# Kernel tuning notes

Hardware: AMD Instinct MI355X
Metric: run time of the kernel (lower is better)

## Reference

```python
import jax, jax.numpy as jnp
from jax import lax
import numpy as np

D_MODEL = 1024
BATCH = 8
SEQ = 2048
DEPTH = 4
DEC_BATCH = 128
DEC_SEQ = 4

A_HEADS = 4
A_DK = D_MODEL // A_HEADS
A_DV = D_MODEL // A_HEADS
A_WIDTH = A_HEADS * A_DV
A_CHUNK = 128
B_WIDTH = D_MODEL
B_GROUPS = 4
B_CHUNK = 128
C_WIDTH = D_MODEL
C_BLOCKS = 8
C_BLK = C_WIDTH // C_BLOCKS
CONV_W = 4
LRU_C = 8.0
N_BRANCH = 3
ALPHA = float((2 * DEPTH) ** 0.25)
BETA = float((8 * DEPTH) ** -0.25)
LN_EPS = 1e-5
IN_WIDTH = 5 * A_WIDTH + 2 * A_HEADS + 3 * B_WIDTH + 2 * C_WIDTH + N_BRANCH * D_MODEL
F_OFF = 5 * A_WIDTH + A_HEADS


def _split_points():
    sizes = (A_WIDTH,) * 5 + (A_HEADS,) * 2 + (B_WIDTH,) * 3 + (C_WIDTH,) * 2 + (D_MODEL,) * N_BRANCH
    return [int(s) for s in np.cumsum(sizes)[:-1]]


def layer_norm(x, g, b):
    xf = x.astype(jnp.float32)
    mu = xf.mean(-1, keepdims=True)
    var = jnp.mean(jnp.square(xf - mu), -1, keepdims=True)
    return ((xf - mu) * lax.rsqrt(var + LN_EPS) * g.astype(jnp.float32) + b.astype(jnp.float32)).astype(x.dtype)


def head_norm(h, g):
    mu = h.mean(-1, keepdims=True)
    var = jnp.mean(jnp.square(h - mu), -1, keepdims=True)
    y = (h - mu) * lax.rsqrt(var + LN_EPS) * g.reshape(A_HEADS, A_DV).astype(jnp.float32)
    return y.reshape(h.shape[0], h.shape[1], A_WIDTH)


def mlstm_chunk(carry, inp):
    c0, n0, m0 = carry
    q, k, v, it, lf = inp
    L = q.shape[2]
    b = jnp.cumsum(lf, axis=-1)
    g = it - b
    m = b + jnp.maximum(m0[..., None], lax.cummax(g, axis=2))
    causal = jnp.tril(jnp.ones((L, L), dtype=bool))
    logd = b[..., :, None] + g[..., None, :] - m[..., :, None]
    dmat = jnp.exp(jnp.where(causal, logd, -jnp.inf))
    s = jnp.einsum('bhtd,bhsd->bhts', q, k) * dmat
    inter = jnp.exp(b + m0[..., None] - m)
    num = inter[..., None] * jnp.einsum('bhtd,bhde->bhte', q, c0) + jnp.einsum('bhts,bhse->bhte', s, v)
    den = inter * jnp.einsum('bhtd,bhd->bht', q, n0) + s.sum(-1)
    h = num / jnp.maximum(jnp.abs(den), jnp.exp(-m))[..., None]
    m_new = m[..., -1]
    w = jnp.exp(b[..., -1:] + g - m_new[..., None])
    decay = jnp.exp(b[..., -1] + m0 - m_new)
    c_new = decay[..., None, None] * c0 + jnp.einsum('bhs,bhsd,bhse->bhde', w, k, v)
    n_new = decay[..., None] * n0 + jnp.einsum('bhs,bhsd->bhd', w, k)
    return (c_new, n_new, m_new), h


def mlstm_seq(q, k, v, it, lf, c0, n0, m0):
    bsz, T = q.shape[0], q.shape[1]
    L = min(A_CHUNK, T)
    nch = T // L

    def to_chunks(a):
        a = jnp.swapaxes(a, 1, 2)
        a = a.reshape(a.shape[:2] + (nch, L) + a.shape[3:])
        return jnp.moveaxis(a, 2, 0)

    (c, n, m), h = lax.scan(mlstm_chunk, (c0, n0, m0),
                            (to_chunks(q), to_chunks(k), to_chunks(v), to_chunks(it), to_chunks(lf)))
    h = jnp.moveaxis(h, 0, 2).reshape(bsz, A_HEADS, T, A_DV)
    return jnp.swapaxes(h, 1, 2), c, n, m


def chunk_spatial_gate(u, v, ws, bs):
    bsz, T, _ = v.shape
    Tp = -(-T // B_CHUNK) * B_CHUNK
    vp = jnp.pad(v, ((0, 0), (0, Tp - T), (0, 0)))
    vc = vp.reshape(bsz, Tp // B_CHUNK, B_CHUNK, B_GROUPS, B_WIDTH // B_GROUPS)
    wm = ws * jnp.tril(jnp.ones((B_CHUNK, B_CHUNK), ws.dtype))
    mixed = jnp.einsum('gts,bnsgc->bntgc', wm, vc) + bs.T[None, None, :, :, None]
    mixed = mixed.reshape(bsz, Tp, B_WIDTH)[:, :T]
    return u * mixed


def causal_conv(x, buf, w, b):
    T = x.shape[1]
    xp = jnp.concatenate([buf.astype(x.dtype), x], axis=1)
    y = b + w[0] * xp[:, 0:T]
    for j in range(1, CONV_W):
        y = y + w[j] * xp[:, j:j + T]
    return y, xp[:, -(CONV_W - 1):]


def rg_lru(x, h0, wa, ba, wx, bx, lam, reset_first):
    bsz, T, _ = x.shape
    xf = x.astype(jnp.float32)
    xb = xf.reshape(bsz, T, C_BLOCKS, C_BLK)
    r = jax.nn.sigmoid(jnp.einsum('btni,nij->btnj', xb, wa.astype(jnp.float32)).reshape(bsz, T, C_WIDTH) + ba)
    i = jax.nn.sigmoid(jnp.einsum('btni,nij->btnj', xb, wx.astype(jnp.float32)).reshape(bsz, T, C_WIDTH) + bx)
    log_a = LRU_C * r * jax.nn.log_sigmoid(lam.astype(jnp.float32))
    a = jnp.exp(log_a)
    mult = jnp.sqrt(-jnp.expm1(2.0 * log_a))
    if reset_first:
        mult = mult.at[:, 0].set(1.0)
    bterm = mult * i * xf
    if h0 is not None:
        bterm = bterm.at[:, 0].add(a[:, 0] * h0.astype(jnp.float32))

    def combine(lhs, rhs):
        a1, b1 = lhs
        a2, b2 = rhs
        return a1 * a2, a2 * b1 + b2

    _, h = lax.associative_scan(combine, (a, bterm), axis=1)
    return h, h[:, -1]


def mixer_layer(x, p, c0, n0, m0, conv_buf, h0, reset_first):
    bsz, T, _ = x.shape
    proj = jnp.einsum('btd,de->bte', x, p['w_in']) + p['b_in']
    (q, k, v_a, o_a, z_a, i_pre, f_pre, u_b, v_b, z_b, x_c, z_c,
     g_a, g_b, g_c) = jnp.split(proj, _split_points(), axis=-1)
    f32 = jnp.float32
    qh = q.astype(f32).reshape(bsz, T, A_HEADS, A_DK)
    kh = k.astype(f32).reshape(bsz, T, A_HEADS, A_DK) * (A_DK ** -0.5)
    vh = v_a.astype(f32).reshape(bsz, T, A_HEADS, A_DV)
    it = i_pre.astype(f32)
    lf = jax.nn.log_sigmoid(f_pre.astype(f32))
    h_a, c_new, n_new, m_new = mlstm_seq(qh, kh, vh, it, lf, c0, n0, m0)
    h_a = jax.nn.sigmoid(o_a.astype(f32)).reshape(bsz, T, A_HEADS, A_DV) * h_a
    y_a = (head_norm(h_a, p['mlstm_norm_g']) * jax.nn.silu(z_a.astype(f32))).astype(x.dtype)
    vn = layer_norm(v_b, p['gmlp_ln_g'], p['gmlp_ln_b'])
    y_b = chunk_spatial_gate(u_b, vn, p['gmlp_ws'], p['gmlp_bs']) * jax.nn.silu(z_b)
    xc, conv_new = causal_conv(x_c, conv_buf, p['lru_conv_w'], p['lru_conv_b'])
    h_c, h_last = rg_lru(xc, h0, p['lru_wa'], p['lru_ba'], p['lru_wx'], p['lru_bx'], p['lru_lambda'], reset_first)
    y_c = (h_c * jax.nn.silu(z_c.astype(f32))).astype(x.dtype)
    merged = (jax.nn.sigmoid(g_a) * (y_a @ p['w_proj_a'])
              + jax.nn.sigmoid(g_b) * (y_b @ p['w_proj_b'])
              + jax.nn.sigmoid(g_c) * (y_c @ p['w_proj_c']))
    out = merged @ p['w_out']
    x_new = layer_norm(ALPHA * x + out, p['ln_g'], p['ln_b'])
    return x_new, c_new, n_new, m_new, conv_new, h_last, vn


def setup_inputs(seed: int = 0) -> dict:
    key = jax.random.key(seed)
    ks = jax.random.split(key, 32)
    f32 = jnp.float32
    nrm = lambda k, shape, s: jax.random.normal(k, shape, f32) * s
    b_in = nrm(ks[8], (DEPTH, IN_WIDTH), 0.01)
    f_bias = jnp.linspace(3.0, 6.0, A_HEADS, dtype=f32)[None, :] + nrm(ks[9], (DEPTH, A_HEADS), 0.01)
    b_in = b_in.at[:, F_OFF:F_OFF + A_HEADS].set(f_bias)
    u = jax.random.uniform(ks[10], (DEPTH, C_WIDTH), f32, 0.9, 0.999)
    s = u ** (1.0 / LRU_C)
    lam = jnp.log(s) - jnp.log1p(-s)
    return {
        'x_prompt': nrm(ks[0], (BATCH, SEQ, D_MODEL), 1.0),
        'x_sample': nrm(ks[1], (DEC_BATCH, DEC_SEQ, D_MODEL), 1.0),
        'state_mlstm_c': nrm(ks[2], (DEPTH, DEC_BATCH, A_HEADS, A_DK, A_DV), 0.1),
        'state_mlstm_n': nrm(ks[3], (DEPTH, DEC_BATCH, A_HEADS, A_DK), 0.5),
        'state_mlstm_m': nrm(ks[4], (DEPTH, DEC_BATCH, A_HEADS), 1.0),
        'state_lru_conv': nrm(ks[5], (DEPTH, DEC_BATCH, CONV_W - 1, C_WIDTH), 1.0),
        'state_lru_h': nrm(ks[6], (DEPTH, DEC_BATCH, C_WIDTH), 0.5),
        'w_in': nrm(ks[7], (DEPTH, D_MODEL, IN_WIDTH), D_MODEL ** -0.5),
        'b_in': b_in,
        'mlstm_norm_g': 1.0 + nrm(ks[11], (DEPTH, A_WIDTH), 0.01),
        'gmlp_ln_g': 1.0 + nrm(ks[12], (DEPTH, B_WIDTH), 0.01),
        'gmlp_ln_b': nrm(ks[13], (DEPTH, B_WIDTH), 0.01),
        'gmlp_ws': nrm(ks[14], (DEPTH, B_GROUPS, B_CHUNK, B_CHUNK), 0.5 * B_CHUNK ** -0.5),
        'gmlp_bs': 1.0 + nrm(ks[15], (DEPTH, B_GROUPS, B_CHUNK), 0.01),
        'lru_conv_w': nrm(ks[16], (DEPTH, CONV_W, C_WIDTH), CONV_W ** -0.5),
        'lru_conv_b': nrm(ks[17], (DEPTH, C_WIDTH), 0.01),
        'lru_wa': nrm(ks[18], (DEPTH, C_BLOCKS, C_BLK, C_BLK), C_BLK ** -0.5),
        'lru_ba': nrm(ks[19], (DEPTH, C_WIDTH), 0.01),
        'lru_wx': nrm(ks[20], (DEPTH, C_BLOCKS, C_BLK, C_BLK), C_BLK ** -0.5),
        'lru_bx': nrm(ks[21], (DEPTH, C_WIDTH), 0.01),
        'lru_lambda': lam,
        'w_proj_a': nrm(ks[22], (DEPTH, A_WIDTH, D_MODEL), BETA * A_WIDTH ** -0.5),
        'w_proj_b': nrm(ks[23], (DEPTH, B_WIDTH, D_MODEL), BETA * B_WIDTH ** -0.5),
        'w_proj_c': nrm(ks[24], (DEPTH, C_WIDTH, D_MODEL), BETA * C_WIDTH ** -0.5),
        'w_out': nrm(ks[25], (DEPTH, D_MODEL, D_MODEL), BETA * D_MODEL ** -0.5),
        'ln_g': 1.0 + nrm(ks[26], (DEPTH, D_MODEL), 0.01),
        'ln_b': nrm(ks[27], (DEPTH, D_MODEL), 0.01),
    }


def reference(x_prompt, x_sample, state_mlstm_c, state_mlstm_n, state_mlstm_m, state_lru_conv, state_lru_h,
              w_in, b_in, mlstm_norm_g, gmlp_ln_g, gmlp_ln_b, gmlp_ws, gmlp_bs, lru_conv_w, lru_conv_b,
              lru_wa, lru_ba, lru_wx, lru_bx, lru_lambda, w_proj_a, w_proj_b, w_proj_c, w_out, ln_g, ln_b):
    f32 = jnp.float32
    bp = x_prompt.shape[0]
    xp, xs = x_prompt, x_sample
    cp_l, np_l, mp_l, convp_l, hp_l = [], [], [], [], []
    cs_l, ns_l, ms_l, convs_l, hs_l, vs_l = [], [], [], [], [], []
    for l in range(DEPTH):
        p = {'w_in': w_in[l], 'b_in': b_in[l], 'mlstm_norm_g': mlstm_norm_g[l],
             'gmlp_ln_g': gmlp_ln_g[l], 'gmlp_ln_b': gmlp_ln_b[l], 'gmlp_ws': gmlp_ws[l], 'gmlp_bs': gmlp_bs[l],
             'lru_conv_w': lru_conv_w[l], 'lru_conv_b': lru_conv_b[l], 'lru_wa': lru_wa[l], 'lru_ba': lru_ba[l],
             'lru_wx': lru_wx[l], 'lru_bx': lru_bx[l], 'lru_lambda': lru_lambda[l],
             'w_proj_a': w_proj_a[l], 'w_proj_b': w_proj_b[l], 'w_proj_c': w_proj_c[l],
             'w_out': w_out[l], 'ln_g': ln_g[l], 'ln_b': ln_b[l]}
        xp, c, n, m, conv, h, _ = mixer_layer(
            xp, p,
            jnp.zeros((bp, A_HEADS, A_DK, A_DV), f32), jnp.zeros((bp, A_HEADS, A_DK), f32),
            jnp.zeros((bp, A_HEADS), f32), jnp.zeros((bp, CONV_W - 1, C_WIDTH), xp.dtype), None, True)
        cp_l.append(c); np_l.append(n); mp_l.append(m); convp_l.append(conv); hp_l.append(h)
        xs, c, n, m, conv, h, vn = mixer_layer(
            xs, p,
            state_mlstm_c[l].astype(f32), state_mlstm_n[l].astype(f32), state_mlstm_m[l].astype(f32),
            state_lru_conv[l], state_lru_h[l], False)
# ... rest of the reference not shown
```

## Files before the change

### kernel.hip

```cpp
#include <hip/hip_runtime.h>
#include <hip/hip_cooperative_groups.h>
#include <cstdio>
#include <cstdint>
namespace cg = cooperative_groups;

typedef unsigned short bf16_t;
typedef short bf16x8 __attribute__((ext_vector_type(8)));
typedef short s16x4 __attribute__((ext_vector_type(4)));
typedef float f32x4 __attribute__((ext_vector_type(4)));
#define LDSP(T) __attribute__((address_space(3))) T*

constexpr int D = 1024, NPR = 16384, NSM = 512, MT = 16896, NL = 4, SEQ = 2048;
constexpr int INW = 13320, NPJ = 13312;
constexpr int C_Q = 0, C_K = 1024, C_V = 2048, C_O = 3072, C_ZA = 4096, C_UB = 5120, C_VB = 6144, C_ZB = 7168,
              C_XC = 8192, C_ZC = 9216, C_GA = 10240;
constexpr float ALPHA = 1.6817928305074292f;
constexpr float EPS = 1e-5f;
constexpr int LDS_TOTAL = 150 * 1024;
#ifndef DUP_PHASE
#define DUP_PHASE -1
#endif
#define GSYNC xcd_barrier(xb)
#define REP(k) for (int rep_ = 0; rep_ < ((DUP_PHASE == (k)) ? 2 : 1); ++rep_)

constexpr size_t W_WTIN = 0;
constexpr size_t W_WTP = W_WTIN + (size_t)NL * NPJ * D * 2;
constexpr size_t W_WTL = W_WTP + (size_t)NL * 4 * D * D * 2;
constexpr size_t W_WM = W_WTL + (size_t)NL * 2 * 8 * 128 * 128 * 2;
constexpr size_t W_XB = W_WM + (size_t)NL * 4 * 128 * 128 * 2;
constexpr size_t W_XF = W_XB + (size_t)MT * D * 2;
constexpr size_t W_GATE = W_XF + (size_t)MT * D * 4;
constexpr size_t W_P = W_GATE + (size_t)MT * 8 * 4;
constexpr size_t W_PRE = W_P + (size_t)MT * NPJ * 2;
constexpr size_t W_MF = W_PRE + (size_t)MT * D * 4;
constexpr size_t W_MB = W_MF + (size_t)MT * D * 4;
constexpr size_t W_Y = W_MB + (size_t)MT * D * 2;
constexpr size_t W_G = W_Y + (size_t)3 * MT * D * 2;
constexpr size_t W_MX = W_G + (size_t)32 * 2048 * 4;
constexpr size_t W_EM = W_MX + (size_t)32 * 2048 * 4;
constexpr size_t W_LH = W_EM + (size_t)32 * 2048 * 4;
constexpr size_t W_LA = W_LH + (size_t)NPR * D * 2;
constexpr size_t W_LE = W_LA + (size_t)NPR * D * 2;
constexpr size_t W_BAR = W_LE + (size_t)8 * 16 * 1024 * 2 * 4;
constexpr size_t W_QCT = W_BAR + 3456 * 4;
constexpr size_t W_CTL_END = W_QCT + 4 * 256;
constexpr size_t W_END = W_CTL_END;

constexpr size_t O_Y = 0;
constexpr size_t O_CP = (size_t)MT * D;
constexpr size_t O_NP = O_CP + (size_t)NL * 8 * 4 * 256 * 256;
constexpr size_t O_MP = O_NP + (size_t)NL * 8 * 4 * 256;
constexpr size_t O_CONVP = O_MP + (size_t)NL * 8 * 4;
constexpr size_t O_HP = O_CONVP + (size_t)NL * 8 * 3 * 1024;
constexpr size_t O_CS = O_HP + (size_t)NL * 8 * 1024;
constexpr size_t O_NS = O_CS + (size_t)NL * 128 * 4 * 256 * 256;
constexpr size_t O_MS = O_NS + (size_t)NL * 128 * 4 * 256;
constexpr size_t O_CONVS = O_MS + (size_t)NL * 128 * 4;
constexpr size_t O_HS = O_CONVS + (size_t)NL * 128 * 3 * 1024;
constexpr size_t O_VS = O_HS + (size_t)NL * 128 * 1024;
constexpr size_t O_END = O_VS + (size_t)NL * 128 * 4 * 1024;

enum { I_XP = 0, I_XS, I_SC, I_SN, I_SM, I_SCONV, I_SH, I_WIN, I_BIN, I_NORMG, I_GLNG, I_GLNB, I_GWS, I_GBS, I_CONVW,
       I_CONVB, I_WA, I_BA, I_WX, I_BX, I_LAM, I_WPA, I_WPB, I_WPC, I_WOUT, I_LNG, I_LNB };

struct Params {
  const float* in[27];
  float* out;
  char* ws;
};

__device__ __forceinline__ bf16_t f2bf(float f) {
  unsigned u = __float_as_uint(f);
  u += 0x7fffu + ((u >> 16) & 1u);
  return (bf16_t)(u >> 16);
}
__device__ __forceinline__ float bf2f(bf16_t h) { return __uint_as_float(((unsigned)h) << 16); }
__device__ __forceinline__ unsigned pk2(float a, float b) {
  unsigned r;
  asm("v_cvt_pk_bf16_f32 %0, %1, %2" : "=v"(r) : "v"(a), "v"(b));
  return r;
}
__device__ __forceinline__ float bflo(unsigned u) { return __uint_as_float(u << 16); }
__device__ __forceinline__ float bfhi(unsigned u) { return __uint_as_float(u & 0xffff0000u); }
__device__ __forceinline__ float sigm(float x) { return __builtin_amdgcn_rcpf(1.f + __expf(-x)); }
__device__ __forceinline__ float silu(float x) { return x * sigm(x); }
__device__ __forceinline__ float logsig(float x) { return fminf(x, 0.f) - log1pf(__expf(-fabsf(x))); }
__device__ __forceinline__ float shf(float v, int src) {
  return __int_as_float(__builtin_amdgcn_ds_bpermute(src << 2, __float_as_int(v)));
}
#define SHX(v, o) shf((v), lane ^ (o))
#define SHU(v, o) shf((v), (lane >= (o)) ? lane - (o) : lane)
__device__ __forceinline__ float wave_sum_l(float v, int lane) {
#pragma unroll
  for (int o = 1; o < 64; o <<= 1) v += shf(v, lane ^ o);
  return v;
}
#define wave_sum(v) wave_sum_l((v), lane)
__device__ __forceinline__ f32x4 mfma16(bf16x8 a, bf16x8 b, f32x4 c) {
  return __builtin_amdgcn_mfma_f32_16x16x32_bf16(a, b, c, 0, 0, 0);
}
__device__ __forceinline__ bf16x8 frag_t(const bf16_t* T, int stride, int r0, int k0, int lane) {
  const int fr = lane & 15, fq = lane >> 4;
  const bf16_t* q = T + (k0 + fq * 8 + (fr >> 2)) * stride + r0 + (fr & 3) * 4;
  s16x4 a = __builtin_amdgcn_ds_read_tr16_b64_v4i16((LDSP(s16x4))q);
  s16x4 b = __builtin_amdgcn_ds_read_tr16_b64_v4i16((LDSP(s16x4))(q + 4 * stride));
  bf16x8 r = {a[0], a[1], a[2], a[3], b[0], b[1], b[2], b[3]};
  return r;
}
__device__ __forceinline__ void unpack8(uint4 v, float* f) {
  f[0] = bflo(v.x); f[1] = bfhi(v.x); f[2] = bflo(v.y); f[3] = bfhi(v.y);
  f[4] = bflo(v.z); f[5] = bfhi(v.z); f[6] = bflo(v.w); f[7] = bfhi(v.w);
}
__device__ __forceinline__ uint4 pack8(const float* f) {
  uint4 o; o.x = pk2(f[0], f[1]); o.y = pk2(f[2], f[3]); o.z = pk2(f[4], f[5]); o.w = pk2(f[6], f[7]);
  return o;
}

__device__ __forceinline__ int otid() { int t = threadIdx.x; asm volatile("" : "+v"(t)); return t; }

__device__ __forceinline__ void tconv_item(const float* src, int lds_, bf16_t* dst, int ldd, int k0, int n0s, int n0d,
                                           float* scr, int lane) {
#pragma unroll 8
  for (int i = 0; i < 32; ++i) {
    const int kk = 2 * i + (lane >> 5);
    scr[kk * 33 + (lane & 31)] = src[(size_t)(k0 + kk) * lds_ + n0s + (lane & 31)];
  }
  const int c = lane & 7;
#pragma unroll
  for (int j = 0; j < 4; ++j) {
    const int n = (lane >> 3) + 8 * j;
    const float* t = scr + (8 * c) * 33 + n;
    uint4 o;
    o.x = pk2(t[0 * 33], t[1 * 33]); o.y = pk2(t[2 * 33], t[3 * 33]);
    o.z = pk2(t[4 * 33], t[5 * 33]); o.w = pk2(t[6 * 33], t[7 * 33]);
    *(uint4*)(dst + (size_t)(n0d + n) * ldd + k0 + 8 * c) = o;
  }
}

__device__ __forceinline__ void phase_convert(const Params& p, char* smem) {
  const int tid = otid(), lane = tid & 63, wid = tid >> 6;
  float* scr = (float*)smem + wid * (64 * 33);
  constexpr int N_IN = NL * 16 * 416, N_PJ = NL * 4 * 16 * 32, N_LR = NL * 2 * 8 * 8;
  for (int it = blockIdx.x * 8 + wid; it < N_IN + N_PJ + N_LR; it += gridDim.x * 8) {
    int r = it;
    if (r < N_IN) {
      int l = r / (16 * 416), q = r % (16 * 416), kt = q / 416, nt = q % 416;
      int n0d = nt * 32, n0s = n0d + (n0d >= 5120 ? 8 : 0);
      tconv_item(p.in[I_WIN] + (size_t)l * D * INW, INW, (bf16_t*)(p.ws + W_WTIN) + (size_t)l * NPJ * D, D, kt * 64, n0s,
                 n0d, scr, lane);
      continue;
    }
    r -= N_IN;
    if (r < N_PJ) {
      int lm = r >> 9, q = r & 511, kt = q >> 5, nt = q & 31, l = lm >> 2, mat = lm & 3;
      const float* src = p.in[I_WPA + mat] + (size_t)l * D * D;
      tconv_item(src, D, (bf16_t*)(p.ws + W_WTP) + (size_t)lm * D * D, D, kt * 64, nt * 32, nt * 32, scr, lane);
      continue;
    }
    r -= N_PJ;
    {
      int q = r & 7, lmn = r >> 3, n = lmn & 7, mat = (lmn >> 3) & 1, l = lmn >> 4;
      const float* src = p.in[mat ? I_WX : I_WA] + (size_t)(l * 8 + n) * 16384;
      tconv_item(src, 128, (bf16_t*)(p.ws + W_WTL) + (size_t)((l * 2 + mat) * 8 + n) * 16384, 128, (q >> 2) * 64,
                 (q & 3) * 32, (q & 3) * 32, scr, lane);
    }
  }
  __syncthreads();
  bf16_t* wm = (bf16_t*)(p.ws + W_WM);
  const float* gws = p.in[I_GWS];
  for (int idx = blockIdx.x * 512 + otid(); idx < NL * 4 * 128 * 128; idx += gridDim.x * 512) {
    int t = (idx >> 7) & 127, s = idx & 127;
    wm[idx] = f2bf(s <= t ? gws[idx] : 0.f);
  }
}

__device__ __forceinline__ void row_pass(const Params& p, int l, char* smem) {
  const int tid = otid(), lane = tid & 63, wid = tid >> 6;
  float* sWg = (float*)smem;
  if (l < NL) {
    const float* w = p.in[I_WIN] + (size_t)l * D * INW;
    for (int idx = tid; idx < 8192; idx += 512) {
      int j = idx >> 10, k = idx & 1023;
      sWg[idx] = w[(size_t)k * INW + 5120 + j];
    }
  }
  __syncthreads();
  bf16_t* XB = (bf16_t*)(p.ws + W_XB);
  float* XF = (float*)(p.ws + W_XF);
  const float* PRE = (const float*)(p.ws + W_PRE);
  float* GATE = (float*)(p.ws + W_GATE);
  for (int r = blockIdx.x * 8 + wid; r < MT; r += gridDim.x * 8) {
    float4 v[4];
    if (l == 0) {
      const float* src = r < NPR ? p.in[I_XP] + (size_t)r * D : p.in[I_XS] + (size_t)(r - NPR) * D;
#pragma unroll
      for (int i = 0; i < 4; ++i) v[i] = ((const float4*)src)[lane + 64 * i];
    } else {
      const float* src = PRE + (size_t)r * D;
      float s = 0.f;
// ... 500 lines not shown
  const int tid = otid(), lane = tid & 63, wid = tid >> 6;
  float* sq = (float*)smem;
  float* sk = sq + 1024;
  float* sv = sk + 1024;
  float* sn0 = sv + 1024;
  float* sqk = sn0 + 256;
  float* ssc = sqk + 32;
  float* sst = ssc + 32;
  float* snum = sst + 32;
  const bf16_t* P = (const bf16_t*)(p.ws + W_P);
  const float* GATE = (const float*)(p.ws + W_GATE);
  const size_t R0 = (size_t)NPR + b * 4;
  const size_t sidx = ((size_t)l * 128 + b) * 4 + h;
#pragma unroll
  for (int i = 0; i < 6; ++i) {
    int idx = tid + 512 * i, which = idx >> 10, t = (idx >> 8) & 3, d = idx & 255;
    sq[idx] = bf2f(P[(R0 + t) * NPJ + which * 1024 + h * 256 + d]);
  }
  if (tid < 256) sn0[tid] = p.in[I_SN][sidx * 256 + tid];
  const float m0 = p.in[I_SM][sidx];
  float g[4], cm[4], mm[4];
  {
    float bc = 0.f, run = m0;
#pragma unroll
    for (int t = 0; t < 4; ++t) {
      float itv = GATE[(R0 + t) * 8 + h];
      bc += logsig(GATE[(R0 + t) * 8 + 4 + h]);
      g[t] = itv - bc;
      run = fmaxf(run, g[t]);
      cm[t] = run;
      mm[t] = bc + run;
    }
  }
  __syncthreads();
  {
    const int pp = tid >> 5, li = tid & 31, t = pp >> 2, s = pp & 3;
    float part = 0.f;
#pragma unroll
    for (int d8 = 0; d8 < 8; ++d8) part += sq[t * 256 + li * 8 + d8] * sk[s * 256 + li * 8 + d8];
#pragma unroll
    for (int o = 16; o >= 1; o >>= 1) part += SHX(part, o);
    if (li == 0) sqk[pp] = part * 0.0625f;
    float part2 = 0.f;
    const int t2 = pp & 3;
#pragma unroll
    for (int d8 = 0; d8 < 8; ++d8) part2 += sq[t2 * 256 + li * 8 + d8] * sn0[li * 8 + d8];
#pragma unroll
    for (int o = 16; o >= 1; o >>= 1) part2 += SHX(part2, o);
    if (li == 0 && pp < 4) sqk[16 + pp] = part2;
  }
  __syncthreads();
  float w[4];
#pragma unroll
  for (int s = 0; s < 4; ++s) w[s] = __expf(g[s] - cm[3]) * 0.0625f;
  const float decay = __expf(m0 - cm[3]);
  if (tid == 0) {
#pragma unroll
    for (int t = 0; t < 4; ++t) {
      const float inter = __expf(m0 - cm[t]);
      float dsum = inter * sqk[16 + t];
#pragma unroll
      for (int s = 0; s < 4; ++s) {
        float st = (s <= t) ? sqk[t * 4 + s] * __expf(g[s] - cm[t]) : 0.f;
        ssc[t * 4 + s] = st;
        dsum += st;
      }
      ssc[16 + t] = inter;
      ssc[20 + t] = 1.f / fmaxf(fabsf(dsum), __expf(-mm[t]));
    }
  }
#pragma unroll
  for (int i = 0; i < 2; ++i) {
    int idx = tid + 512 * i;
    sk[idx] *= w[idx >> 8];
  }
  __syncthreads();
  {
    const int e4 = lane * 4, d0 = wid * 32;
    float4 vv[4], np[4];
#pragma unroll
    for (int s = 0; s < 4; ++s) { vv[s] = *(const float4*)(sv + s * 256 + e4); np[s] = float4{0.f, 0.f, 0.f, 0.f}; }
    const float* c0p = p.in[I_SC] + sidx * 65536;
    float* cop = p.out + O_CS + sidx * 65536;
#pragma unroll 1
    for (int dd = 0; dd < 32; dd += 8) {
      float4 c[8];
#pragma unroll
      for (int u = 0; u < 8; ++u) c[u] = *(const float4*)(c0p + (size_t)(d0 + dd + u) * 256 + e4);
#pragma unroll
      for (int u = 0; u < 8; ++u) {
        const int d = d0 + dd + u;
        float4 cn = {decay * c[u].x, decay * c[u].y, decay * c[u].z, decay * c[u].w};
#pragma unroll
        for (int t = 0; t < 4; ++t) {
          const float qv = sq[t * 256 + d], kv = sk[t * 256 + d];
          np[t].x += qv * c[u].x; np[t].y += qv * c[u].y; np[t].z += qv * c[u].z; np[t].w += qv * c[u].w;
          cn.x += kv * vv[t].x; cn.y += kv * vv[t].y; cn.z += kv * vv[t].z; cn.w += kv * vv[t].w;
        }
        *(float4*)(cop + (size_t)d * 256 + e4) = cn;
      }
    }
#pragma unroll
    for (int t = 0; t < 4; ++t) *(float4*)(snum + (wid * 4 + t) * 256 + e4) = np[t];
  }
  __syncthreads();
  {
    const int t = tid >> 7, e2 = (tid & 127) * 2;
    float hv[2];
    const unsigned ov = *(const unsigned*)(P + (R0 + t) * NPJ + C_O + h * 256 + e2);
    const float o2[2] = {bflo(ov), bfhi(ov)};
    const float inter = ssc[16 + t], dnm = ssc[20 + t];
#pragma unroll
    for (int k = 0; k < 2; ++k) {
      const int e = e2 + k;
      float a = 0.f;
#pragma unroll
      for (int w8 = 0; w8 < 8; ++w8) a += snum[(w8 * 4 + t) * 256 + e];
      float x = inter * a;
#pragma unroll
      for (int s = 0; s < 4; ++s) x += ssc[t * 4 + s] * sv[s * 256 + e];
      hv[k] = x * dnm * sigm(o2[k]);
    }
    float a1 = wave_sum(hv[0] + hv[1]), a2 = wave_sum(hv[0] * hv[0] + hv[1] * hv[1]);
    if (lane == 0) { sst[wid * 2] = a1; sst[wid * 2 + 1] = a2; }
    __syncthreads();
    const float mean = (sst[(2 * t) * 2] + sst[(2 * t + 1) * 2]) * (1.f / 256.f);
    const float var = (sst[(2 * t) * 2 + 1] + sst[(2 * t + 1) * 2 + 1]) * (1.f / 256.f) - mean * mean;
    const float rstd = rsqrtf(fmaxf(var, 0.f) + EPS);
    const unsigned zv = *(const unsigned*)(P + (R0 + t) * NPJ + C_ZA + h * 256 + e2);
    const float* ng = p.in[I_NORMG] + (size_t)l * D + h * 256 + e2;
    float y0 = (hv[0] - mean) * rstd * ng[0] * silu(bflo(zv));
    float y1 = (hv[1] - mean) * rstd * ng[1] * silu(bfhi(zv));
    __hip_atomic_store((unsigned*)((bf16_t*)(p.ws + W_Y) + (R0 + t) * D + h * 256 + e2), pk2(y0, y1), __ATOMIC_RELAXED,
                       __HIP_MEMORY_SCOPE_AGENT);
  }
  if (tid < 256) {
    float nn = decay * sn0[tid];
#pragma unroll
    for (int s = 0; s < 4; ++s) nn += sk[s * 256 + tid];
    p.out[O_NS + sidx * 256 + tid] = nn;
  }
  if (tid == 0) p.out[O_MS + sidx] = mm[3];
  __syncthreads();
}

__device__ __forceinline__ void gmlp_prompt(const Params& p, int l, int b, int chunk, int g, char* smem) {
  const int tid = otid(), lane = tid & 63, wid = tid >> 6, fr = lane & 15, fq = lane >> 4, wr = wid >> 2, wc = wid & 3;
  bf16_t* sVn = (bf16_t*)smem;
  bf16_t* sW = (bf16_t*)(smem + 69632);
  float* sMu = (float*)(smem + 69632 + 34816);
  float* sRs = sMu + 128;
  const bf16_t* P = (const bf16_t*)(p.ws + W_P);
  const size_t R0 = (size_t)b * SEQ + chunk * 128;
  for (int rr = 0; rr < 16; ++rr) {
    const int s = wid * 16 + rr;
    const bf16_t* rp = P + (R0 + s) * NPJ + C_VB;
    float f[16];
    unpack8(*(const uint4*)(rp + lane * 8), f);
    unpack8(*(const uint4*)(rp + 512 + lane * 8), f + 8);
    float a = 0.f, q = 0.f;
#pragma unroll
    for (int e = 0; e < 16; ++e) { a += f[e]; q += f[e] * f[e]; }
    a = wave_sum(a); q = wave_sum(q);
    if (lane == 0) {
      const float mean = a * (1.f / D);
      sMu[s] = mean;
      sRs[s] = rsqrtf(fmaxf(q * (1.f / D) - mean * mean, 0.f) + EPS);
    }
  }
  __syncthreads();
  const float* lg = p.in[I_GLNG] + (size_t)l * D + g * 256;
  const float* lb = p.in[I_GLNB] + (size_t)l * D + g * 256;
#pragma unroll
  for (int i = 0; i < 8; ++i) {
    int c = tid + 512 * i, r = c >> 5, c8 = c & 31;
    float f[8];
    unpack8(*(const uint4*)(P + (R0 + r) * NPJ + C_VB + g * 256 + c8 * 8), f);
    const float mu = sMu[r], rs = sRs[r];
    const float4 g0 = *(const float4*)(lg + c8 * 8), g1 = *(const float4*)(lg + c8 * 8 + 4);
    const float4 b0 = *(const float4*)(lb + c8 * 8), b1 = *(const float4*)(lb + c8 * 8 + 4);
    f[0] = (f[0] - mu) * rs * g0.x + b0.x; f[1] = (f[1] - mu) * rs * g0.y + b0.y;
    f[2] = (f[2] - mu) * rs * g0.z + b0.z; f[3] = (f[3] - mu) * rs * g0.w + b0.w;
    f[4] = (f[4] - mu) * rs * g1.x + b1.x; f[5] = (f[5] - mu) * rs * g1.y + b1.y;
    f[6] = (f[6] - mu) * rs * g1.z + b1.z; f[7] = (f[7] - mu) * rs * g1.w + b1.w;
    *(uint4*)(sVn + r * 272 + c8 * 8) = pack8(f);
  }
  const bf16_t* wm = (const bf16_t*)(p.ws + W_WM) + (size_t)(l * 4 + g) * 16384;
#pragma unroll
  for (int i = 0; i < 4; ++i) {
    int c = tid + 512 * i, r = c >> 4, c8 = c & 15;
    *(uint4*)(sW + r * 136 + c8 * 8) = *(const uint4*)(wm + r * 128 + c8 * 8);
  }
  __syncthreads();
  f32x4 acc[4][4];
#pragma unroll
  for (int m = 0; m < 4; ++m)
#pragma unroll
    for (int n = 0; n < 4; ++n) acc[m][n] = f32x4{0.f, 0.f, 0.f, 0.f};
#pragma unroll
  for (int kk = 0; kk < 4; ++kk) {
    bf16x8 tf[4];
#pragma unroll
    for (int m = 0; m < 4; ++m) tf[m] = *(const bf16x8*)(sW + (wr * 64 + m * 16 + fr) * 136 + kk * 32 + fq * 8);
#pragma unroll
    for (int n = 0; n < 4; ++n) {
      bf16x8 cf = frag_t(sVn, 272, wc * 64 + n * 16, kk * 32, lane);
#pragma unroll
      for (int m = 0; m < 4; ++m) acc[m][n] = mfma16(cf, tf[m], acc[m][n]);
    }
  }
  bf16_t* Y1 = (bf16_t*)(p.ws + W_Y) + (size_t)MT * D;
  const float* bs = p.in[I_GBS] + (size_t)(l * 4 + g) * 128;
#pragma unroll
  for (int m = 0; m < 4; ++m) {
    const int t = wr * 64 + m * 16 + fr;
    const float bsv = bs[t];
    const size_t row = R0 + t;
#pragma unroll
    for (int n = 0; n < 4; ++n) {
      const int col = g * 256 + wc * 64 + n * 16 + fq * 4;
      const uint2 uv = *(const uint2*)(P + row * NPJ + C_UB + col);
      const uint2 zv = *(const uint2*)(P + row * NPJ + C_ZB + col);
      const float u[4] = {bflo(uv.x), bfhi(uv.x), bflo(uv.y), bfhi(uv.y)};
      const float z[4] = {bflo(zv.x), bfhi(zv.x), bflo(zv.y), bfhi(zv.y)};
      float y[4];
#pragma unroll
      for (int r = 0; r < 4; ++r) y[r] = u[r] * (acc[m][n][r] + bsv) * silu(z[r]);
      uint2 o; o.x = pk2(y[0], y[1]); o.y = pk2(y[2], y[3]);
      *(uint2*)(Y1 + row * D + col) = o;
    }
  }
  __syncthreads();
}

__device__ __forceinline__ void gmlp_sample(const Params& p, int l, int b, char* smem) {
  const int tid = otid(), lane = tid & 63, wid = tid >> 6;
  float* svn = (float*)smem;
  const bf16_t* P = (const bf16_t*)(p.ws + W_P);
  const size_t R0 = (size_t)NPR + b * 4;
  if (wid < 4) {
    const int t = wid;
    const bf16_t* rp = P + (R0 + t) * NPJ + C_VB;
    float f[16];
    unpack8(*(const uint4*)(rp + lane * 8), f);
    unpack8(*(const uint4*)(rp + 512 + lane * 8), f + 8);
    float a = 0.f;
#pragma unroll
    for (int e = 0; e < 16; ++e) a += f[e];
    const float mean = wave_sum(a) * (1.f / D);
    float q = 0.f;
#pragma unroll
    for (int e = 0; e < 16; ++e) { f[e] -= mean; q += f[e] * f[e]; }
    const float rs = rsqrtf(wave_sum(q) * (1.f / D) + EPS);
    const float* lg = p.in[I_GLNG] + (size_t)l * D;
    const float* lb = p.in[I_GLNB] + (size_t)l * D;
    float* ov = p.out + O_VS + (((size_t)l * 128 + b) * 4 + t) * D;
#pragma unroll
    for (int hh = 0; hh < 2; ++hh) {
      const int c0 = hh * 512 + lane * 8;
#pragma unroll
      for (int e = 0; e < 8; ++e) f[hh * 8 + e] = f[hh * 8 + e] * rs * lg[c0 + e] + lb[c0 + e];
      *(float4*)(svn + t * 1024 + c0) = float4{f[hh * 8], f[hh * 8 + 1], f[hh * 8 + 2], f[hh * 8 + 3]};
      *(float4*)(svn + t * 1024 + c0 + 4) = float4{f[hh * 8 + 4], f[hh * 8 + 5], f[hh * 8 + 6], f[hh * 8 + 7]};
      *(float4*)(ov + c0) = float4{f[hh * 8], f[hh * 8 + 1], f[hh * 8 + 2], f[hh * 8 + 3]};
      *(float4*)(ov + c0 + 4) = float4{f[hh * 8 + 4], f[hh * 8 + 5], f[hh * 8 + 6], f[hh * 8 + 7]};
    }
  }
  __syncthreads();
  bf16_t* Y1 = (bf16_t*)(p.ws + W_Y) + (size_t)MT * D;
#pragma unroll
  for (int i = 0; i < 8; ++i) {
    const int idx = tid + 512 * i, t = idx >> 10, c = idx & 1023, g = c >> 8;
    const float* wrow = p.in[I_GWS] + ((size_t)(l * 4 + g) * 128 + t) * 128;
    float mixed = p.in[I_GBS][(size_t)(l * 4 + g) * 128 + t];
#pragma unroll
    for (int s = 0; s < 4; ++s)
      if (s <= t) mixed += wrow[s] * svn[s * 1024 + c];
    const float u = bf2f(P[(R0 + t) * NPJ + C_UB + c]), z = bf2f(P[(R0 + t) * NPJ + C_ZB + c]);
    __hip_atomic_store(Y1 + (R0 + t) * D + c, f2bf(u * mixed * silu(z)), __ATOMIC_RELAXED, __HIP_MEMORY_SCOPE_AGENT);
  }
  __syncthreads();
}

__device__ __forceinline__ void lru_gemm_pass(const Params& p, int l, int mat, int cp, const bf16_t* sX, bf16_t* sWt,
                                              f32x4 (&acc)[8][2]) {
  const int tid = otid(), lane = tid & 63, wid = tid >> 6, fr = lane & 15, fq = lane >> 4;
  const bf16_t* src = (const bf16_t*)(p.ws + W_WTL) + (size_t)((l * 2 + mat) * 8 + cp * 2) * 16384;
  __syncthreads();
#pragma unroll
  for (int i = 0; i < 8; ++i) {
    int c = tid + 512 * i, r = c >> 4, c8 = c & 15;
    *(uint4*)(sWt + r * 136 + c8 * 8) = *(const uint4*)(src + r * 128 + c8 * 8);
  }
  __syncthreads();
  const int kb = (wid >> 2) * 128;
#pragma unroll
  for (int m = 0; m < 8; ++m) { acc[m][0] = f32x4{0.f, 0.f, 0.f, 0.f}; acc[m][1] = f32x4{0.f, 0.f, 0.f, 0.f}; }
#pragma unroll
  for (int kk = 0; kk < 4; ++kk) {
    bf16x8 wf0 = *(const bf16x8*)(sWt + (wid * 32 + fr) * 136 + kk * 32 + fq * 8);
    bf16x8 wf1 = *(const bf16x8*)(sWt + (wid * 32 + 16 + fr) * 136 + kk * 32 + fq * 8);
#pragma unroll
    for (int m = 0; m < 8; ++m) {
      bf16x8 xf = *(const bf16x8*)(sX + (m * 16 + fr) * 264 + kb + kk * 32 + fq * 8);
      acc[m][0] = mfma16(xf, wf0, acc[m][0]);
      acc[m][1] = mfma16(xf, wf1, acc[m][1]);
    }
  }
}

__device__ __forceinline__ void lru_tile(const Params& p, int l, int tile, int cp, bool sample, char* smem) {
  const int tid = otid(), lane = tid & 63, wid = tid >> 6, fr = lane & 15, fq = lane >> 4;
  bf16_t* sX = (bf16_t*)smem;
  bf16_t* sWt = (bf16_t*)(smem + 67584);
  const bf16_t* P = (const bf16_t*)(p.ws + W_P);
  {
    const int cg8 = tid & 31, tg = tid >> 5, c = cp * 256 + cg8 * 8;
    float w0[8], w1[8], w2[8], w3[8], bb[8];
    const float* cw = p.in[I_CONVW] + (size_t)l * 4 * D + c;
#pragma unroll
    for (int e = 0; e < 8; ++e) { w0[e] = cw[e]; w1[e] = cw[D + e]; w2[e] = cw[2 * D + e]; w3[e] = cw[3 * D + e]; bb[e] = p.in[I_CONVB][(size_t)l * D + c + e]; }
// ... 190 lines not shown
      } else {
        const uint2 o = *mf;
        v.x += bflo(o.x); v.y += bfhi(o.x); v.z += bflo(o.y); v.w += bfhi(o.y);
        uint2 ob; ob.x = pk2(v.x, v.y); ob.y = pk2(v.z, v.w);
        if (br == 1) *mf = ob;
        else *(uint2*)(MB + (size_t)row * D + col) = ob;
      }
    }
  }
}
__device__ __forceinline__ void x5_unit(const Params& p, int l, int pm, int pn, char* smem) {
  const bf16_t* A = (const bf16_t*)(p.ws + W_MB);
  const bf16_t* Bt = (const bf16_t*)(p.ws + W_WTP) + (size_t)(l * 4 + 3) * D * D;
  float* PRE = (float*)(p.ws + W_PRE);
  const float* XF = (const float*)(p.ws + W_XF);
  f32x4 acc[2][2][4][2];
  gemm_tile(A, Bt, pm * 256, pn * 256, smem, acc);
  EPI_IDX
  EPI_LOOP {
    const int row = pm * 256 + ai * 128 + wr * 64 + m * 16 + fr, col = pn * 256 + bj * 128 + wc * 32 + n * 16 + fq * 4;
    const float* xr = (l == 0) ? (row < NPR ? p.in[I_XP] + (size_t)row * D : p.in[I_XS] + (size_t)(row - NPR) * D)
                               : XF + (size_t)row * D;
    const float4 xv = *(const float4*)(xr + col);
    float4 v = {ALPHA * xv.x + acc[ai][bj][m][n][0], ALPHA * xv.y + acc[ai][bj][m][n][1],
                ALPHA * xv.z + acc[ai][bj][m][n][2], ALPHA * xv.w + acc[ai][bj][m][n][3]};
    *(float4*)(PRE + (size_t)row * D + col) = v;
  }
}
__device__ __forceinline__ void dep_signal(unsigned* ctr) {
  asm volatile("s_waitcnt vmcnt(0)" ::: "memory");
  __syncthreads();
  if (threadIdx.x == 0) {
    __builtin_amdgcn_fence(__ATOMIC_RELEASE, "agent");
    asm volatile("s_waitcnt vmcnt(0)" ::: "memory");
    (void)__hip_atomic_fetch_add(ctr, 1u, __ATOMIC_RELAXED, __HIP_MEMORY_SCOPE_AGENT);
  }
}
__device__ __forceinline__ void dep_signal_wt(unsigned* ctr) {
  asm volatile("s_waitcnt vmcnt(0)" ::: "memory");
  __syncthreads();
  if (threadIdx.x == 0) (void)__hip_atomic_fetch_add(ctr, 1u, __ATOMIC_RELAXED, __HIP_MEMORY_SCOPE_AGENT);
}
__device__ __forceinline__ void dep_wait(unsigned* ctr, unsigned target) {
  if (threadIdx.x == 0) {
    unsigned sp = 0;
    while (__hip_atomic_load(ctr, __ATOMIC_RELAXED, __HIP_MEMORY_SCOPE_AGENT) < target) {
      __builtin_amdgcn_s_sleep(2);
      if (++sp > (1u << 24)) break;
    }
    __builtin_amdgcn_fence(__ATOMIC_ACQUIRE, "agent");
    asm volatile("s_waitcnt vmcnt(0)" ::: "memory");
  }
  __syncthreads();
}

#define XB_TMO 128
#define XB_XCNT(j) (256 + 64 * (j))
#define XB_XSUB(j) (1280 + 64 * (j))
#define XB_XGEN(j) (2304 + 64 * (j))
#define XB_TOP 3328
#define XB_TOPGEN 3392
#define XCD_BAR_WORDS 3456
#define XB_SPIN_CAP (1u << 22)
__device__ __forceinline__ unsigned xb_ld(unsigned* p) { return __hip_atomic_load(p, __ATOMIC_RELAXED, __HIP_MEMORY_SCOPE_AGENT); }
__device__ __forceinline__ unsigned xb_add(unsigned* p, unsigned v) { return __hip_atomic_fetch_add(p, v, __ATOMIC_RELAXED, __HIP_MEMORY_SCOPE_AGENT); }
__device__ __forceinline__ unsigned xb_xcc_id() { return (unsigned)__builtin_amdgcn_s_getreg((3 << 11) | 20) & 0xFu; }
#define XB_SPIN(cond, bar) do { unsigned _sp = 0; while (cond) { __builtin_amdgcn_s_sleep(1); \
    if ((++_sp & 255u) == 0u) { if (xb_ld(&(bar)[XB_TMO])) break; if (_sp > XB_SPIN_CAP) { atomicAdd(&(bar)[XB_TMO], 1u); break; } } } } while (0)
struct XcdBarrier { unsigned* bar; unsigned x; volatile LDSP(unsigned) st; };
__device__ __forceinline__ XcdBarrier xcd_barrier_post(unsigned* bar, volatile LDSP(unsigned) st) {
  XcdBarrier b; b.bar = bar; b.x = xb_xcc_id(); b.st = st;
  if (threadIdx.x == 0) (void)xb_add(&bar[XB_XCNT(b.x)], 1u);
  return b;
}
__device__ __forceinline__ void xcd_barrier_complete(unsigned* bar, unsigned x, unsigned& nloc, unsigned& nx) {
  const unsigned G = gridDim.x * gridDim.y * gridDim.z;
  unsigned sum, cnt, mine, sp = 0u;
  for (;;) {
    sum = 0u; cnt = 0u; mine = 0u;
#pragma unroll
    for (unsigned j = 0; j < 16; ++j) { const unsigned c = xb_ld(&bar[XB_XCNT(j)]); sum += c; cnt += (c > 0u) ? 1u : 0u; mine = (j == x) ? c : mine; }
    if (sum == G) break;
    __builtin_amdgcn_s_sleep(1);
    if ((++sp & 255u) == 0u) { if (xb_ld(&bar[XB_TMO])) break; if (sp > XB_SPIN_CAP) { atomicAdd(&bar[XB_TMO], 1u); break; } }
  }
  nloc = mine > 0u ? mine : 1u; nx = cnt > 0u ? cnt : 1u;
}
__device__ __forceinline__ void xcd_barrier(const XcdBarrier& b) {
  asm volatile("s_waitcnt vmcnt(0)" ::: "memory");
  __syncthreads();
  if (threadIdx.x == 0) {
    unsigned* bar = b.bar;
    __builtin_amdgcn_s_waitcnt(0);
    unsigned nloc = b.st[0], nx = b.st[1];
    if (nloc == 0u) { xcd_barrier_complete(bar, b.x, nloc, nx); b.st[0] = nloc; b.st[1] = nx; }
    const unsigned old = xb_add(&bar[XB_XSUB(b.x)], 1u);
    const unsigned gen = old / nloc;
    if (old + 1u == (gen + 1u) * nloc) {
      __builtin_amdgcn_fence(__ATOMIC_RELEASE, "agent");
      asm volatile("s_waitcnt vmcnt(0)" ::: "memory");
      const unsigned og = xb_add(&bar[XB_TOP], 1u);
      const unsigned tg = og / nx;
      if (og + 1u == (tg + 1u) * nx) xb_add(&bar[XB_TOPGEN], 1u);
      else XB_SPIN(xb_ld(&bar[XB_TOPGEN]) == tg, bar);
      __builtin_amdgcn_fence(__ATOMIC_ACQUIRE, "agent");
      xb_add(&bar[XB_XGEN(b.x)], 1u);
      asm volatile("s_waitcnt vmcnt(0)" ::: "memory");
    } else {
      XB_SPIN(xb_ld(&bar[XB_XGEN(b.x)]) == gen, bar);
      __builtin_amdgcn_fence(__ATOMIC_ACQUIRE, "agent");
      asm volatile("s_waitcnt vmcnt(0)" ::: "memory");
    }
  }
  __syncthreads();
}

__global__ void __launch_bounds__(512) mega(Params p) {
  extern __shared__ __attribute__((aligned(16))) char smem[];
  cg::grid_group grid = cg::this_grid();
  const int G = gridDim.x, bid = blockIdx.x;
  volatile LDSP(unsigned) xst = (volatile LDSP(unsigned))(smem + LDS_TOTAL - 16);
  if (threadIdx.x == 0) { xst[0] = 0u; xst[1] = 0u; xst[2] = 0u; xst[3] = 0u; }
  __syncthreads();
  XcdBarrier xb = xcd_barrier_post((unsigned*)(p.ws + W_BAR), xst);
  phase_convert(p, smem);
  row_pass(p, 0, smem);
  grid.sync();
#pragma unroll 1
  for (int l = 0; l < NL; ++l) {
    for (int it = bid; it < 32; it += G) mlstm_scalars(p, l, it, smem);
    REP(0) {
      const bf16_t* A = (const bf16_t*)(p.ws + W_XB);
      const bf16_t* Bt = (const bf16_t*)(p.ws + W_WTIN) + (size_t)l * NPJ * D;
      const float* bias = p.in[I_BIN] + (size_t)l * INW;
      bf16_t* const P = (bf16_t*)(p.ws + W_P);
      bool primed = false;
#pragma unroll 1
      for (int L = bid; L < 66 * 52; L += G) {
        int pm, pn; tile_map(L, 66, 52, pm, pn, 4);
        f32x4 acc[2][2][4][2];
        gemm_tile(A, Bt, pm * 256, pn * 256, smem, acc, primed);
        EPI_IDX
        float4 bvv[2][2];
#pragma unroll
        for (int bj = 0; bj < 2; ++bj)
#pragma unroll
          for (int n = 0; n < 2; ++n) {
            const int col = pn * 256 + bj * 128 + wc * 32 + n * 16 + fq * 4;
            bvv[bj][n] = *(const float4*)(bias + col + (col >= 5120 ? 8 : 0));
          }
        asm volatile("s_waitcnt vmcnt(0)" ::: "memory");
        primed = (L + G < 66 * 52);
        if (primed) { int pm2, pn2; tile_map(L + G, 66, 52, pm2, pn2, 4); gemm_tile(A, Bt, pm2 * 256, pn2 * 256, smem, acc, false, true); }
        EPI_LOOP {
          const int row = pm * 256 + ai * 128 + wr * 64 + m * 16 + fr, col = pn * 256 + bj * 128 + wc * 32 + n * 16 + fq * 4;
          const float4 bv = bvv[bj][n];
          uint2 o;
          o.x = pk2(acc[ai][bj][m][n][0] + bv.x, acc[ai][bj][m][n][1] + bv.y);
          o.y = pk2(acc[ai][bj][m][n][2] + bv.z, acc[ai][bj][m][n][3] + bv.w);
          *(uint2*)(P + (size_t)row * NPJ + col) = o;
        }
      }
    }
    GSYNC;
    {
      constexpr int Q_S = 656, Q_X4 = Q_S + 8, Q_F1 = Q_X4 + 256, Q_X5 = Q_F1 + 8, Q_FN = Q_X5 + 128, Q_F2 = Q_FN + 128, Q_LR = Q_F2 + 512,
                    Q_F3 = Q_LR + 128, Q_G2 = Q_F3 + 512;
      unsigned* qbase = (unsigned*)(p.ws + W_QCT) + l * 64;
      volatile LDSP(int) qslot = (volatile LDSP(int))(smem + LDS_TOTAL - 32);
      if (threadIdx.x == 0) qslot[0] = (int)xb_add(qbase, 1u);
      __syncthreads();
      int it = qslot[0];
#pragma unroll 1
      while (it < Q_G2) {
        __syncthreads();
        int nxt = 0;
        int r = it, fq_ = -1, fbh = 0;
        if (r >= Q_X4 && r < Q_F1) { fq_ = 15 - ((r - Q_X4) >> 5); fbh = (r - Q_X4) & 31; }
        else if (r >= Q_FN && r < Q_F2) { fq_ = 7 - ((r - Q_FN) >> 5); fbh = (r - Q_FN) & 31; }
        else if (r >= Q_LR && r < Q_F3) { fq_ = 3 - ((r - Q_LR) >> 5); fbh = (r - Q_LR) & 31; }
        if (fq_ < 0 && threadIdx.x == 0) nxt = (int)xb_add(qbase, 1u);
        if (fq_ >= 0) { mlstm_flash(p, l, fbh, fq_, smem); if (threadIdx.x == 0) nxt = (int)xb_add(qbase, 1u); }
        else if (r < Q_S) {
          if (r < 512) mlstm_sample(p, l, r >> 2, r & 3, smem);
          else if (r < 640) gmlp_sample(p, l, r - 512, smem);
          else lru_tile(p, l, (r - 640) >> 2, r & 3, true, smem);
          dep_signal_wt(qbase + 16);
        }
        else if (r < Q_X4) { r -= Q_S; dep_wait(qbase + 16, 656u); x4_unit(p, l, 64 + (r >> 2), r & 3, smem); dep_signal(qbase + 32 + 16 * (r >> 2)); }
        else if (r < Q_X5) { r -= Q_F1; dep_wait(qbase + 32 + 16 * (r >> 2), 4u); x5_unit(p, l, 64 + (r >> 2), r & 3, smem); }
        else if (r < Q_FN) { r -= Q_X5; mlstm_final(p, l, r >> 2, r & 3, smem); }
        else if (r < Q_LR) { r -= Q_F2; lru_tile(p, l, r >> 2, r & 3, false, smem); }
        else { r -= Q_F3; gmlp_prompt(p, l, r >> 6, (r >> 2) & 15, r & 3, smem); }
        if (threadIdx.x == 0) qslot[0] = nxt;
        __syncthreads();
        it = qslot[0];
      }
    }
    GSYNC;
    for (int it = bid; it < 256; it += G) lru_fix(p, l, it >> 1, it & 1);
    GSYNC;
#pragma unroll 1
    for (int L = bid; L < 64 * 4; L += G) { int pm, pn; tile_map(L, 64, 4, pm, pn); x4_unit(p, l, pm, pn, smem); }
    GSYNC;
#pragma unroll 1
    for (int L = bid; L < 64 * 4; L += G) { int pm, pn; tile_map(L, 64, 4, pm, pn); x5_unit(p, l, pm, pn, smem); }
    GSYNC;
    row_pass(p, l + 1, smem);
    GSYNC;
  }
}

extern "C" void kernel_launch(void* const* d_in, const int* in_sizes, int n_in, void* d_out, int out_size, void* d_ws,
                              size_t ws_size, hipStream_t stream) {
  constexpr size_t kLds = LDS_TOTAL;
  static int grid_blocks = 0;
  if (!grid_blocks) {
    int dev = 0, cus = 0, per_cu = 0;
    (void)hipGetDevice(&dev);
    (void)hipDeviceGetAttribute(&cus, hipDeviceAttributeMultiprocessorCount, dev);
    (void)hipFuncSetAttribute((const void*)mega, hipFuncAttributeMaxDynamicSharedMemorySize, (int)kLds);
    (void)hipOccupancyMaxActiveBlocksPerMultiprocessor(&per_cu, (const void*)mega, 512, kLds);
    if (per_cu < 1) per_cu = 1;
    grid_blocks = cus * per_cu;
    if (grid_blocks % 8) grid_blocks -= grid_blocks % 8;
    if (ws_size < W_END || n_in != 27 || (size_t)out_size != O_END)
      fprintf(stderr, "kernel_launch: unexpected sizes ws %zu (need %zu) n_in %d out %d (expect %zu)\n", ws_size,
              (size_t)W_END, n_in, out_size, (size_t)O_END);
  }
  (void)hipMemsetAsync((char*)d_ws + W_BAR, 0, W_CTL_END - W_BAR, stream);
  Params p{};
  for (int i = 0; i < 27; ++i) p.in[i] = (const float*)d_in[i];
  p.out = (float*)d_out;
  p.ws = (char*)d_ws;
  void* args[] = {&p};
  hipError_t e = hipLaunchCooperativeKernel((const void*)mega, dim3(grid_blocks), dim3(512), args, kLds, stream);
  if (e != hipSuccess) fprintf(stderr, "cooperative launch failed: %s (grid %d)\n", hipGetErrorString(e), grid_blocks);
}
```

Before: 5.346 ms.

## Fuse gMLP LayerNorm row statistics into input-projection GEMM epilogue

The input-projection GEMM epilogue now accumulates per-row partial sums and sums of squares of the fp32 values for the gMLP V-branch columns, for prompt tiles only. It reduces them across lanes and writes 16 partials per row into a new workspace region. The gMLP prompt stage then reads those partials instead of re-reading 1024 bf16 values per row and doing wave reductions. This trades extra epilogue arithmetic, shuffles and a small global write for less memory traffic in the gMLP stage. Statistics now come from unrounded fp32 values, which differs slightly from stats taken on the stored bf16 data.

```diff
diff --git a/kernel.hip b/kernel.hip
--- a/kernel.hip
+++ b/kernel.hip
@@ -44,7 +44,8 @@
 constexpr size_t W_BAR = W_LE + (size_t)8 * 16 * 1024 * 2 * 4;
 constexpr size_t W_QCT = W_BAR + 3456 * 4;
 constexpr size_t W_CTL_END = W_QCT + 4 * 256;
-constexpr size_t W_END = W_CTL_END;
+constexpr size_t W_ST = W_CTL_END;
+constexpr size_t W_END = W_ST + (size_t)16 * NPR * 2 * 4;
 
 constexpr size_t O_Y = 0;
 constexpr size_t O_CP = (size_t)MT * D;
@@ -851,21 +852,14 @@
   float* sRs = sMu + 128;
   const bf16_t* P = (const bf16_t*)(p.ws + W_P);
   const size_t R0 = (size_t)b * SEQ + chunk * 128;
-  for (int rr = 0; rr < 16; ++rr) {
-    const int s = wid * 16 + rr;
-    const bf16_t* rp = P + (R0 + s) * NPJ + C_VB;
-    float f[16];
-    unpack8(*(const uint4*)(rp + lane * 8), f);
-    unpack8(*(const uint4*)(rp + 512 + lane * 8), f + 8);
+  if (tid < 128) {
+    const float2* st = (const float2*)(p.ws + W_ST) + R0 + tid;
     float a = 0.f, q = 0.f;
 #pragma unroll
-    for (int e = 0; e < 16; ++e) { a += f[e]; q += f[e] * f[e]; }
-    a = wave_sum(a); q = wave_sum(q);
-    if (lane == 0) {
-      const float mean = a * (1.f / D);
-      sMu[s] = mean;
-      sRs[s] = rsqrtf(fmaxf(q * (1.f / D) - mean * mean, 0.f) + EPS);
-    }
+    for (int k = 0; k < 16; ++k) { const float2 v = st[(size_t)k * NPR]; a += v.x; q += v.y; }
+    const float mean = a * (1.f / D);
+    sMu[tid] = mean;
+    sRs[tid] = rsqrtf(fmaxf(q * (1.f / D) - mean * mean, 0.f) + EPS);
   }
   __syncthreads();
   const float* lg = p.in[I_GLNG] + (size_t)l * D + g * 256;
@@ -1362,13 +1356,37 @@
         asm volatile("s_waitcnt vmcnt(0)" ::: "memory");
         primed = (L + G < 66 * 52);
         if (primed) { int pm2, pn2; tile_map(L + G, 66, 52, pm2, pn2, 4); gemm_tile(A, Bt, pm2 * 256, pn2 * 256, smem, acc, false, true); }
+        const bool vbt = (pm < 64) && (pn >= 24) && (pn < 28);
+        float st1[2][4], st2[2][4];
+#pragma unroll
+        for (int ai = 0; ai < 2; ++ai)
+#pragma unroll
+          for (int m = 0; m < 4; ++m) { st1[ai][m] = 0.f; st2[ai][m] = 0.f; }
         EPI_LOOP {
           const int row = pm * 256 + ai * 128 + wr * 64 + m * 16 + fr, col = pn * 256 + bj * 128 + wc * 32 + n * 16 + fq * 4;
           const float4 bv = bvv[bj][n];
+          const float v0 = acc[ai][bj][m][n][0] + bv.x, v1 = acc[ai][bj][m][n][1] + bv.y;
+          const float v2 = acc[ai][bj][m][n][2] + bv.z, v3 = acc[ai][bj][m][n][3] + bv.w;
+          if (vbt) {
+            st1[ai][m] += (v0 + v1) + (v2 + v3);
+            st2[ai][m] += (v0 * v0 + v1 * v1) + (v2 * v2 + v3 * v3);
+          }
           uint2 o;
-          o.x = pk2(acc[ai][bj][m][n][0] + bv.x, acc[ai][bj][m][n][1] + bv.y);
-          o.y = pk2(acc[ai][bj][m][n][2] + bv.z, acc[ai][bj][m][n][3] + bv.w);
+          o.x = pk2(v0, v1);
+          o.y = pk2(v2, v3);
           *(uint2*)(P + (size_t)row * NPJ + col) = o;
+        }
+        if (vbt) {
+          float2* st = (float2*)(p.ws + W_ST) + (size_t)((pn - 24) * 4 + wc) * NPR;
+#pragma unroll
+          for (int ai = 0; ai < 2; ++ai)
+#pragma unroll
+            for (int m = 0; m < 4; ++m) {
+              float s1 = st1[ai][m], s2 = st2[ai][m];
+              s1 += SHX(s1, 16); s1 += SHX(s1, 32);
+              s2 += SHX(s2, 16); s2 += SHX(s2, 32);
+              if (fq == 0) st[pm * 256 + ai * 128 + wr * 64 + m * 16 + fr] = float2{s1, s2};
+            }
         }
       }
     }
```

Measured after the change: 5.251 ms. About the same (-1.8%).
